# Kernel tuning notes

Hardware: AMD Instinct MI355X
Metric: run time of the kernel (lower is better)

Reference implementation:

```python
"""Hybrid streaming-encoder trunk with interleaved token mixers.

Layer i uses token mixer (i mod 3) on the pre-normalised residual stream:
  0 = S5 diagonal complex state-space mixer (64 groups of 16 channels, 64-dim state each) + GLU
  1 = differential attention (8 heads, rotary, block-causal chunk mask)
  2 = multi-scale causal pooling mixer (4 channel groups, windows 2/4/8/16)
Every layer is followed by a squared-ReLU MLP (4 * D_MODEL hidden). Pre-RMSNorm before every
sub-layer, plain residual adds, one final RMSNorm. All mixers are chunk-causal (CHUNK = 64).
Input  x: (BATCH, SEQ, D_MODEL) float32
Output y: (BATCH, SEQ, D_MODEL)
"""
import math
import jax
import jax.numpy as jnp
from jax import lax

D_MODEL = 1024
BATCH = 16
SEQ = 2048
DEPTH = 4

CHUNK = 64
N_MIXERS = 3
S5_GROUP = 16
S5_GROUPS = D_MODEL // S5_GROUP
S5_STATE = 64
S5_DT_MIN = 0.001
S5_DT_MAX = 0.1
DA_HEAD_DIM = 64
DA_HEADS = D_MODEL // (2 * DA_HEAD_DIM)
ROPE_THETA = 10000.0
Q_BLOCK = 128
POOL_WINDOWS = (2, 4, 8, 16)
POOL_GROUP = D_MODEL // len(POOL_WINDOWS)
D_FF = 4 * D_MODEL
EPS = 1e-6
N_S5 = (DEPTH + 2) // 3
N_DA = (DEPTH + 1) // 3
N_POOL = DEPTH // 3


def rmsnorm(x, g):
    xf = x.astype(jnp.float32)
    y = xf * lax.rsqrt(jnp.mean(xf * xf, axis=-1, keepdims=True) + EPS)
    return y * g.astype(jnp.float32)


def cmul(ar, ai, br, bi):
    return ar * br - ai * bi, ar * bi + ai * br


def s5_mixer(h, w_in, lam_re, lam_im, log_step, b_re, b_im, c_re, c_im, d_skip, w_gate, w_out):
    bsz, seq, _ = h.shape
    f32 = jnp.float32
    u = (h @ w_in).astype(f32)
    lr = jnp.minimum(lam_re.astype(f32), -1e-4)
    li = lam_im.astype(f32)
    dt = jnp.exp(log_step.astype(f32))[:, None]
    mag = jnp.exp(lr * dt)
    abar_re = mag * jnp.cos(li * dt)
    abar_im = mag * jnp.sin(li * dt)
    den = lr * lr + li * li
    nr = abar_re - 1.0
    f_re = (nr * lr + abar_im * li) / den
    f_im = (abar_im * lr - nr * li) / den
    bbar_re, bbar_im = cmul(f_re[..., None], f_im[..., None], b_re, b_im)
    n_chunks = seq // CHUNK
    ug = u.reshape(bsz, n_chunks, CHUNK, S5_GROUPS, S5_GROUP)
    ug = jnp.moveaxis(ug, 1, 0)
    a_re = jnp.broadcast_to(abar_re, (bsz, CHUNK, S5_GROUPS, S5_STATE))
    a_im = jnp.broadcast_to(abar_im, (bsz, CHUNK, S5_GROUPS, S5_STATE))

    def combine(e1, e2):
        a1r, a1i, b1r, b1i = e1
        a2r, a2i, b2r, b2i = e2
        ar, ai = cmul(a2r, a2i, a1r, a1i)
        br, bi = cmul(a2r, a2i, b1r, b1i)
        return ar, ai, br + b2r, bi + b2i

    def chunk_step(carry, u_c):
        h_re, h_im = carry
        bu_re = jnp.einsum('btgh,gph->btgp', u_c, bbar_re)
        bu_im = jnp.einsum('btgh,gph->btgp', u_c, bbar_im)
        pw_re, pw_im, xr, xi = lax.associative_scan(combine, (a_re, a_im, bu_re, bu_im), axis=1)
        cr, ci = cmul(pw_re, pw_im, h_re[:, None], h_im[:, None])
        xr = xr + cr
        xi = xi + ci
        y = jnp.einsum('btgp,ghp->btgh', xr, c_re) - jnp.einsum('btgp,ghp->btgh', xi, c_im)
        return (xr[:, -1], xi[:, -1]), y

    h0 = jnp.zeros((bsz, S5_GROUPS, S5_STATE), f32)
    _, ys = lax.scan(chunk_step, (h0, h0), ug)
    y = jnp.moveaxis(ys, 0, 1).reshape(bsz, seq, D_MODEL) + d_skip * u
    z = jax.nn.gelu(y)
    z = z * jax.nn.sigmoid(z @ w_gate)
    return z @ w_out


def apply_rope(t, cos, sin):
    half = t.shape[-1] // 2
    t1, t2 = t[..., :half], t[..., half:]
    c = cos[None, :, None, None, :]
    s = sin[None, :, None, None, :]
    return jnp.concatenate([t1 * c - t2 * s, t2 * c + t1 * s], axis=-1)


def diff_attn_mixer(h, w_qkv, lq1, lk1, lq2, lk2, subln, w_o, lam_init):
    bsz, seq, _ = h.shape
    f32 = jnp.float32
    qkv = h @ w_qkv
    q, k, v = jnp.split(qkv, 3, axis=-1)
    q = q.reshape(bsz, seq, DA_HEADS, 2, DA_HEAD_DIM).astype(f32)
    k = k.reshape(bsz, seq, DA_HEADS, 2, DA_HEAD_DIM).astype(f32)
    v = v.reshape(bsz, seq, DA_HEADS, 2 * DA_HEAD_DIM).astype(f32)
    pos = jnp.arange(seq, dtype=f32)
    inv_freq = ROPE_THETA ** (-jnp.arange(0, DA_HEAD_DIM, 2, dtype=f32) / DA_HEAD_DIM)
    ang = pos[:, None] * inv_freq[None, :]
    cos, sin = jnp.cos(ang), jnp.sin(ang)
    q = apply_rope(q, cos, sin) * (DA_HEAD_DIM ** -0.5)
    k = apply_rope(k, cos, sin)
    lam = (jnp.exp(jnp.sum(lq1.astype(f32) * lk1.astype(f32)))
           - jnp.exp(jnp.sum(lq2.astype(f32) * lk2.astype(f32))) + lam_init)
    n_blk = seq // Q_BLOCK
    qb = jnp.moveaxis(q.reshape(bsz, n_blk, Q_BLOCK, DA_HEADS, 2, DA_HEAD_DIM), 1, 0)
    k_chunk = jnp.arange(seq) // CHUNK

    def block(args):
        q_blk, j = args
        s = jnp.einsum('bqhmd,bkhmd->bhmqk', q_blk, k)
        q_chunk = (j * Q_BLOCK + jnp.arange(Q_BLOCK)) // CHUNK
        mask = k_chunk[None, :] <= q_chunk[:, None]
        p = jax.nn.softmax(jnp.where(mask, s, -jnp.inf), axis=-1)
        a = p[:, :, 0] - lam * p[:, :, 1]
        return jnp.einsum('bhqk,bkhe->bqhe', a, v)

    o = lax.map(block, (qb, jnp.arange(n_blk)))
    o = jnp.moveaxis(o, 0, 1).reshape(bsz, seq, DA_HEADS, 2 * DA_HEAD_DIM)
    o = o * lax.rsqrt(jnp.mean(o * o, axis=-1, keepdims=True) + EPS) * subln.astype(f32) * (1.0 - lam_init)
    return o.reshape(bsz, seq, D_MODEL) @ w_o


def pool_mixer(h, w_pool, scale):
    bsz, seq, _ = h.shape
    cs = jnp.cumsum(h, axis=1)
    t = jnp.arange(1, seq + 1, dtype=jnp.float32)[None, :, None]
    outs = []
    for g, w in enumerate(POOL_WINDOWS):
        sl = slice(g * POOL_GROUP, (g + 1) * POOL_GROUP)
        c = cs[..., sl]
        prev = jnp.pad(c, ((0, 0), (w, 0), (0, 0)))[:, :seq]
        mean = (c - prev) / jnp.minimum(t, float(w))
        outs.append(mean - h[..., sl])
    p = jnp.stack(outs, axis=2)
    y = jnp.einsum('bsgc,gcd->bsgd', p, w_pool).reshape(bsz, seq, D_MODEL)
    return y * scale


def sqrelu_mlp(h, w1, w2):
    return jnp.square(jax.nn.relu(h @ w1)) @ w2


def setup_inputs(seed: int = 0) -> dict:
    key = jax.random.key(seed)
    ks = iter(jax.random.split(key, 32))
    f32 = jnp.float32

    def nrm(shape, scale):
        return jax.random.normal(next(ks), shape, f32) * scale

    D, G, P, H = D_MODEL, S5_GROUPS, S5_STATE, S5_GROUP
    x = nrm((BATCH, SEQ, D), 1.0)
    norm_mix = 1.0 + nrm((DEPTH, D), 0.02)
    norm_mlp = 1.0 + nrm((DEPTH, D), 0.02)
    norm_final = 1.0 + nrm((D,), 0.02)
    s5_w_in = nrm((N_S5, D, D), D ** -0.5)
    s5_lam_re = -0.5 + nrm((N_S5, G, P), 0.01)
    s5_lam_im = math.pi * jnp.arange(P, dtype=f32) + nrm((N_S5, G, P), 0.01)
    s5_log_step = jax.random.uniform(next(ks), (N_S5, G), f32, math.log(S5_DT_MIN), math.log(S5_DT_MAX))
    s5_b_re = nrm((N_S5, G, P, H), (2 * H) ** -0.5)
    s5_b_im = nrm((N_S5, G, P, H), (2 * H) ** -0.5)
    s5_c_re = nrm((N_S5, G, H, P), 0.5)
    s5_c_im = nrm((N_S5, G, H, P), 0.5)
    s5_d = nrm((N_S5, D), 1.0)
    s5_w_gate = nrm((N_S5, D, D), D ** -0.5)
    s5_w_out = nrm((N_S5, D, D), D ** -0.5)
    da_w_qkv = nrm((N_DA, D, 3 * D), D ** -0.5)
    da_lam_q1 = nrm((N_DA, DA_HEAD_DIM), 0.1)
    da_lam_k1 = nrm((N_DA, DA_HEAD_DIM), 0.1)
    da_lam_q2 = nrm((N_DA, DA_HEAD_DIM), 0.1)
    da_lam_k2 = nrm((N_DA, DA_HEAD_DIM), 0.1)
    da_subln = 1.0 + nrm((N_DA, 2 * DA_HEAD_DIM), 0.02)
    da_w_o = nrm((N_DA, D, D), D ** -0.5)
    pool_w = nrm((N_POOL, len(POOL_WINDOWS), POOL_GROUP, POOL_GROUP), POOL_GROUP ** -0.5)
    pool_scale = 1.0 + nrm((N_POOL, D), 0.1)
    mlp_w1 = nrm((DEPTH, D, D_FF), D ** -0.5)
    mlp_w2 = nrm((DEPTH, D_FF, D), D_FF ** -0.5)
    return {'x': x, 'norm_mix': norm_mix, 'norm_mlp': norm_mlp, 'norm_final': norm_final,
            's5_w_in': s5_w_in, 's5_lam_re': s5_lam_re, 's5_lam_im': s5_lam_im, 's5_log_step': s5_log_step,
            's5_b_re': s5_b_re, 's5_b_im': s5_b_im, 's5_c_re': s5_c_re, 's5_c_im': s5_c_im, 's5_d': s5_d,
            's5_w_gate': s5_w_gate, 's5_w_out': s5_w_out,
            'da_w_qkv': da_w_qkv, 'da_lam_q1': da_lam_q1, 'da_lam_k1': da_lam_k1, 'da_lam_q2': da_lam_q2,
            'da_lam_k2': da_lam_k2, 'da_subln': da_subln, 'da_w_o': da_w_o,
            'pool_w': pool_w, 'pool_scale': pool_scale, 'mlp_w1': mlp_w1, 'mlp_w2': mlp_w2}


def reference(x, norm_mix, norm_mlp, norm_final,
              s5_w_in, s5_lam_re, s5_lam_im, s5_log_step, s5_b_re, s5_b_im, s5_c_re, s5_c_im, s5_d,
              s5_w_gate, s5_w_out,
              da_w_qkv, da_lam_q1, da_lam_k1, da_lam_q2, da_lam_k2, da_subln, da_w_o,
              pool_w, pool_scale, mlp_w1, mlp_w2):
    for i in range(DEPTH):
        kind, j = i % N_MIXERS, i // N_MIXERS
        h = rmsnorm(x, norm_mix[i])
        if kind == 0:
            m = s5_mixer(h, s5_w_in[j], s5_lam_re[j], s5_lam_im[j], s5_log_step[j], s5_b_re[j], s5_b_im[j],
                         s5_c_re[j], s5_c_im[j], s5_d[j], s5_w_gate[j], s5_w_out[j])
        elif kind == 1:
            lam_init = 0.8 - 0.6 * math.exp(-0.3 * i)
            m = diff_attn_mixer(h, da_w_qkv[j], da_lam_q1[j], da_lam_k1[j], da_lam_q2[j], da_lam_k2[j],
                                da_subln[j], da_w_o[j], lam_init)
        else:
            m = pool_mixer(h, pool_w[j], pool_scale[j])
        x = x + m.astype(x.dtype)
        h = rmsnorm(x, norm_mlp[i])
        x = x + sqrelu_mlp(h, mlp_w1[i], mlp_w2[i]).astype(x.dtype)
    return rmsnorm(x, norm_final).astype(x.dtype)
```

## Files before the change

### kernel.hip

```cpp
#include <hip/hip_runtime.h>
#include <hip/hip_cooperative_groups.h>
#include <cstdio>
#include <cstdint>
namespace cg = cooperative_groups;

#ifndef ONE_LAUNCH
#define ONE_LAUNCH 1
#endif
#ifndef ONLY_SUB
#define ONLY_SUB -1
#endif
#ifndef DIS_SUB
#define DIS_SUB -2
#endif
#define EN(x) ((ONLY_SUB < 0 || ONLY_SUB == (x)) && (x) != DIS_SUB)
#ifndef REP_MASK
#define REP_MASK 0ull
#endif
#ifndef SSM_GEMM
#define SSM_GEMM 1
#endif

#define LAS __attribute__((address_space(3)))
typedef unsigned short bf16_t;
// ... 2 lines not shown
typedef float f32x16 __attribute__((ext_vector_type(16)));
typedef unsigned u32x4 __attribute__((ext_vector_type(4)));
typedef unsigned u32x2 __attribute__((ext_vector_type(2)));

constexpr int NB = 16, SEQ = 2048, T = NB * SEQ, D = 1024, FF = 4096;
constexpr float EPS = 1e-6f;
constexpr size_t MiB = 1u << 20;
constexpr size_t WS_STATS = 464 * MiB;
constexpr size_t WS_ROPE = 2 * MiB;
constexpr size_t WS_MISC = 2 * MiB + 512 * 1024;
constexpr size_t WS_WIN = 3 * MiB, WS_WGATE = 7 * MiB, WS_WOUT = 11 * MiB;
constexpr size_t WS_WQK = 15 * MiB;
constexpr size_t WS_WV = 19 * MiB;
constexpr size_t WS_WO = 21 * MiB;
constexpr size_t WS_WPOOL = 23 * MiB;
constexpr size_t WS_W1 = 24 * MiB, WS_W2 = 56 * MiB;
constexpr size_t WS_WST = 88 * MiB;
constexpr size_t WS_WSO = 120 * MiB;
constexpr size_t WS_XB = 144 * MiB;
constexpr size_t WS_R = 208 * MiB;
constexpr size_t WS_END = 468 * MiB;
constexpr size_t WS_RSD = WS_MISC + 65536;
constexpr size_t WS_BAR = WS_MISC + 409600;
constexpr size_t WS_APW = WS_MISC + 262144;

__device__ __forceinline__ unsigned cvt_pk_bf16(float lo, float hi) { unsigned r; asm volatile("v_cvt_pk_bf16_f32 %0, %1, %2" : "=v"(r) : "v"(lo), "v"(hi)); return r; }
__device__ __forceinline__ float bf2f(unsigned short b) { return __uint_as_float(((unsigned)b) << 16); }
__device__ __forceinline__ float bflo(unsigned w) { return __uint_as_float(w << 16); }
__device__ __forceinline__ float bfhi(unsigned w) { return __uint_as_float(w & 0xffff0000u); }
__device__ __forceinline__ unsigned short f2bf(float f) { unsigned u = __float_as_uint(f); return (unsigned short)((u + 0x7fffu + ((u >> 16) & 1u)) >> 16); }
__device__ __forceinline__ float gelu_tanh(float y) { const float a = 1.5957691216f * (y + 0.044715f * y * y * y); return y / (1.f + __expf(-a)); }
__device__ __forceinline__ float sigmoidf_(float a) { return 1.f / (1.f + __expf(-a)); }
#define GAS __attribute__((address_space(1)))
typedef GAS u32x4 g_u32x4; typedef GAS u32x2 g_u32x2; typedef GAS f32x4 g_f32x4; typedef GAS float g_f32;
__device__ __forceinline__ u32x4 gld16(const void* p) { return *(const g_u32x4*)p; }
__device__ __forceinline__ f32x4 gldf4(const void* p) { return *(const g_f32x4*)p; }
__device__ __forceinline__ void gst16(void* p, u32x4 v) { *(g_u32x4*)p = v; }
__device__ __forceinline__ void gst16nt(void* p, u32x4 v) { __builtin_nontemporal_store(v, (g_u32x4*)p); }
__device__ __forceinline__ void gstf(void* p, float v) { *(g_f32*)p = v; }
__device__ __forceinline__ f32x4 gldf4nt(const void* p) { return __builtin_nontemporal_load((const g_f32x4*)p); }
__device__ __forceinline__ float red4(float s) {
    { auto rr = __builtin_amdgcn_permlane16_swap(__float_as_uint(s), __float_as_uint(s), false, false); s = __uint_as_float(rr[0]) + __uint_as_float(rr[1]); }
    { auto rr = __builtin_amdgcn_permlane32_swap(__float_as_uint(s), __float_as_uint(s), false, false); s = __uint_as_float(rr[0]) + __uint_as_float(rr[1]); }
    return s; }
__device__ __forceinline__ float rstd_of(const float* ss, int row) { const g_f32x4* p = (const g_f32x4*)(ss + (size_t)row * 16); const f32x4 a = p[0], b = p[1], c = p[2], d = p[3];
    const float s = ((a[0] + a[1]) + (a[2] + a[3])) + ((b[0] + b[1]) + (b[2] + b[3])) + (((c[0] + c[1]) + (c[2] + c[3])) + ((d[0] + d[1]) + (d[2] + d[3]))); return rsqrtf(s * (1.0f / 1024.0f) + EPS); }
// ... 176 lines not shown
#pragma unroll
                for (int m = 0; m < 4; ++m) { const int row = row0 + ai * HALF + m * 16; gst16(O + (size_t)row * T + c, pack8(acc[ai][bj][m][0] * r0, acc[ai][bj][m][1] * r1)); } }
    }
};
struct EpiSsmOut {
    static constexpr bool PERM = true, AFTER_DRAIN = false;
    const bf16_t* AUG; bf16_t* Z; const float* dsk;
    __device__ __forceinline__ void operator()(EPI_ARGS) const {
        const int row0 = u.om * BM + wr * 64 + fr, col0 = wc * 32 + 8 * fq; const int g = u.pn;
        const f32x4 d0 = gldf4(dsk + g * 16 + (col0 & 15)), d1 = gldf4(dsk + g * 16 + (col0 & 15) + 4);
        u32x4 un0 = gld16(AUG + (size_t)row0 * 256 + col0), un1 = gld16(AUG + (size_t)row0 * 256 + col0 + HALF);
#pragma unroll
        for (int idx = 0; idx < 8; ++idx) { const int ai = idx >> 2, m = idx & 3, row = row0 + ai * HALF + m * 16; const u32x4 uc[2] = {un0, un1};
            if (idx < 7) { const int rn = row0 + ((idx + 1) >> 2) * HALF + ((idx + 1) & 3) * 16; un0 = gld16(AUG + (size_t)rn * 256 + col0); un1 = gld16(AUG + (size_t)rn * 256 + col0 + HALF); }
#pragma unroll
            for (int bj = 0; bj < 2; ++bj) { const int c = col0 + bj * HALF; const u32x4 uw = uc[bj];
                f32x4 v0 = acc[ai][bj][m][0], v1 = acc[ai][bj][m][1];
                v0[0] = gelu_tanh(v0[0] + d0[0] * bflo(uw.x)); v0[1] = gelu_tanh(v0[1] + d0[1] * bfhi(uw.x)); v0[2] = gelu_tanh(v0[2] + d0[2] * bflo(uw.y)); v0[3] = gelu_tanh(v0[3] + d0[3] * bfhi(uw.y));
                v1[0] = gelu_tanh(v1[0] + d1[0] * bflo(uw.z)); v1[1] = gelu_tanh(v1[1] + d1[1] * bfhi(uw.z)); v1[2] = gelu_tanh(v1[2] + d1[2] * bflo(uw.w)); v1[3] = gelu_tanh(v1[3] + d1[3] * bfhi(uw.w));
                gst16(Z + (size_t)row * 256 + c, pack8(v0, v1)); } }
    }
};

template <class Epi, size_t KSA = 128, int KSPLIT = 0, bool ALIGN_EPI = true, bool SP2 = true, bool A_NT = false>
__device__ __forceinline__ void gemm_phase(const int tid, LAS unsigned char* lds, const Opnd oa, const Opnd ob, const int K, const Order& S, const Epi& E) {
    const int wid = __builtin_amdgcn_readfirstlane(tid >> 6), lane = tid & 63, wr = wid >> 2, wc = wid & 3, fr = lane & 15, fq = lane >> 4;
    const int nt = K / BK;
    unsigned voffA[2], voffB[2];
#pragma unroll
    for (int i = 0; i < 2; ++i) { int R, C; stage_rc(tid * 16 + i * 8192, R, C); const int Rb = Epi::PERM ? ((R & ~31) + perm32(R & 31)) : R;
        voffA[i] = (unsigned)R * oa.rowB + (unsigned)(C >> 4) * oa.c16B + (unsigned)(C & 15) * 2u; voffB[i] = (unsigned)Rb * ob.rowB + (unsigned)(C >> 4) * ob.c16B + (unsigned)(C & 15) * 2u; }
    const size_t hA = oa.hstep, hB = ob.hstep;
    const unsigned ldsw = (unsigned)wid * 1024u;
    const int aoff = lds_byte(wr * 64 + fr, fq * 8), boff = lds_byte(wc * 32 + fr, fq * 8);
#define PG8_SA(b, h) (((b) * 2 + (h)) * HTB)
#define PG8_SB(b, h) ((4 + (b) * 2 + (h)) * HTB)
    constexpr int AUXA = A_NT ? 2 : 0;
#define PG8_STAGEX(bufoff, gbase, voff, AUX) do { _Pragma("unroll") for (int _i = 0; _i < 2; ++_i) \
        __builtin_amdgcn_global_load_lds((const unsigned*)((const char*)(gbase) + (voff)[_i]), (LAS unsigned*)(lds + (bufoff) + ldsw + _i * 8192), 16, 0, AUX); } while (0)
#define PG8_STAGE(bufoff, gbase, voff) PG8_STAGEX(bufoff, gbase, voff, 0)
#define PG8_LDA(dst, b, h) do { _Pragma("unroll") for (int m = 0; m < 4; ++m) _Pragma("unroll") for (int k = 0; k < 2; ++k) dst[m][k] = *(const LAS bf16x8*)(lds + PG8_SA(b, h) + aoff + m * 2048 + k * 1024); } while (0)
#define PG8_LDB(dst, b, h) do { _Pragma("unroll") for (int n = 0; n < 2; ++n) _Pragma("unroll") for (int k = 0; k < 2; ++k) dst[n][k] = *(const LAS bf16x8*)(lds + PG8_SB(b, h) + boff + n * 2048 + k * 1024); } while (0)
#define PG8_MMA(ai, bj, At, Bt) do { __builtin_amdgcn_s_setprio(1); _Pragma("unroll") for (int m = 0; m < 4; ++m) _Pragma("unroll") for (int n = 0; n < 2; ++n) _Pragma("unroll") for (int k = 0; k < 2; ++k) \
        acc[ai][bj][m][n] = __builtin_amdgcn_mfma_f32_16x16x32_bf16(Bt[n][k], At[m][k], acc[ai][bj][m][n], 0, 0, 0); __builtin_amdgcn_s_setprio(0); } while (0)
#define PG8_WAIT_V(n) asm volatile("s_waitcnt vmcnt(" #n ")" ::: "memory")
#define PG8_WAIT_L(n) asm volatile("s_waitcnt lgkmcnt(" #n ")" ::: "memory")
#define PG8_BAR __builtin_amdgcn_s_barrier()
#define PG8_SCHED __builtin_amdgcn_sched_barrier(0)
    Unit cur, nxt; int ui = 0;
    if (!S.next(0, cur)) return;
    f32x4 acc[2][2][4][2];
#pragma unroll
    for (int a = 0; a < 2; ++a)
#pragma unroll
        for (int b = 0; b < 2; ++b)
#pragma unroll
            for (int m = 0; m < 4; ++m)
#pragma unroll
                for (int n = 0; n < 2; ++n) acc[a][b][m][n] = (f32x4){0.f, 0.f, 0.f, 0.f};
    bf16x8 At[4][2], B0[2][2], B1[2][2];
    const char* cA = oa.base + (size_t)cur.pm * oa.tstep; const char* cB = ob.base + (size_t)cur.pn * ob.tstep; const char* cA2 = oa.base2 + (size_t)cur.pm * oa.tstep;
    constexpr size_t kA1 = KSA, kB1 = 128;
#define PG8_ATILE(c, c2, t) ((KSPLIT > 0 && (t) >= KSPLIT) ? (c2) + (size_t)((t) - KSPLIT) * KSA : (c) + (size_t)(t) * KSA)
    if constexpr (SP2) {
        PG8_STAGE(PG8_SB(0, 0), cB, voffB); PG8_STAGE(PG8_SB(0, 1), cB + hB, voffB); PG8_STAGEX(PG8_SA(0, 0), cA, voffA, AUXA); PG8_STAGEX(PG8_SA(0, 1), cA + hA, voffA, AUXA);
        if (wr == 1) PG8_BAR;
        PG8_WAIT_V(2); PG8_BAR;
        PG8_STAGE(PG8_SB(1, 0), cB + kB1, voffB); PG8_STAGEX(PG8_SA(1, 0), cA + kA1, voffA, AUXA); PG8_STAGE(PG8_SB(1, 1), cB + hB + kB1, voffB);
        PG8_WAIT_V(6); PG8_BAR;
    } else {
        PG8_STAGE(PG8_SB(0, 0), cB, voffB); PG8_STAGEX(PG8_SA(0, 0), cA, voffA, AUXA); PG8_STAGE(PG8_SB(0, 1), cB + hB, voffB); PG8_STAGEX(PG8_SA(0, 1), cA + hA, voffA, AUXA);
        if (wr == 1) PG8_BAR;
        PG8_WAIT_V(4); PG8_BAR;
        PG8_STAGE(PG8_SB(1, 0), cB + kB1, voffB); PG8_STAGEX(PG8_SA(1, 0), cA + kA1, voffA, AUXA); PG8_STAGE(PG8_SB(1, 1), cB + hB + kB1, voffB);
        PG8_WAIT_V(6); PG8_BAR;
    }
    for (;;) {
        const bool has_next = S.next(ui + 1, nxt);
        const char* nA = has_next ? oa.base + (size_t)nxt.pm * oa.tstep : cA; const char* nA2 = has_next ? oa.base2 + (size_t)nxt.pm * oa.tstep : cA2; const char* nB = has_next ? ob.base + (size_t)nxt.pn * ob.tstep : cB;
#pragma nounroll
        for (int t = 0; t < nt; t += 2) {
            const bool last = (t == nt - 2);
            const char* a1 = PG8_ATILE(cA, cA2, t + 1);
            const char* a2 = last ? nA : PG8_ATILE(cA, cA2, t + 2); const char* b2 = last ? nB : cB + (size_t)(t + 2) * 128;
            const char* a3 = last ? nA + kA1 : PG8_ATILE(cA, cA2, t + 3); const char* b3 = b2 + kB1;
            if constexpr (SP2) {
            PG8_LDB(B0, 0, 0); PG8_LDB(B1, 0, 1); PG8_SCHED; PG8_LDA(At, 0, 0); PG8_STAGEX(PG8_SA(1, 1), a1 + hA, voffA, AUXA);
            PG8_WAIT_V(8); PG8_WAIT_L(0); PG8_BAR; PG8_MMA(0, 0, At, B0); PG8_MMA(0, 1, At, B1); PG8_BAR; PG8_SCHED;
            PG8_LDA(At, 0, 1); PG8_STAGE(PG8_SB(0, 0), b2, voffB); PG8_STAGE(PG8_SB(0, 1), b2 + hB, voffB); PG8_STAGEX(PG8_SA(0, 0), a2, voffA, AUXA);
            PG8_WAIT_V(8); PG8_WAIT_L(0); PG8_BAR; PG8_MMA(1, 0, At, B0); PG8_MMA(1, 1, At, B1); PG8_BAR; PG8_SCHED;
            PG8_LDB(B0, 1, 0); PG8_LDB(B1, 1, 1); PG8_SCHED; PG8_LDA(At, 1, 0); PG8_STAGEX(PG8_SA(0, 1), a2 + hA, voffA, AUXA);
            PG8_WAIT_V(8); PG8_WAIT_L(0); PG8_BAR; PG8_MMA(0, 0, At, B0); PG8_MMA(0, 1, At, B1); PG8_BAR; PG8_SCHED;
            PG8_LDA(At, 1, 1); PG8_STAGE(PG8_SB(1, 0), b3, voffB); PG8_STAGE(PG8_SB(1, 1), b3 + hB, voffB); PG8_STAGEX(PG8_SA(1, 0), a3, voffA, AUXA);
            PG8_WAIT_V(8); PG8_WAIT_L(0); PG8_BAR; PG8_MMA(1, 0, At, B0); PG8_MMA(1, 1, At, B1); PG8_BAR; PG8_SCHED;
            } else {
            PG8_LDB(B0, 0, 0); PG8_SCHED; PG8_LDA(At, 0, 0); PG8_STAGEX(PG8_SA(1, 1), a1 + hA, voffA, AUXA);
            PG8_WAIT_L(8); PG8_BAR; PG8_WAIT_L(0); PG8_MMA(0, 0, At, B0); PG8_BAR; PG8_SCHED;
            PG8_LDB(B1, 0, 1); PG8_STAGE(PG8_SB(0, 0), b2, voffB);
            PG8_BAR; PG8_WAIT_L(0); PG8_MMA(0, 1, At, B1); PG8_BAR;
            PG8_LDA(At, 0, 1); PG8_STAGEX(PG8_SA(0, 0), a2, voffA, AUXA);
            PG8_BAR; PG8_WAIT_L(0); PG8_MMA(1, 0, At, B0); PG8_BAR; PG8_SCHED;
            PG8_STAGE(PG8_SB(0, 1), b2 + hB, voffB);
            PG8_WAIT_V(6); PG8_BAR; PG8_MMA(1, 1, At, B1); PG8_BAR;
            PG8_LDB(B0, 1, 0); PG8_SCHED; PG8_LDA(At, 1, 0); PG8_STAGEX(PG8_SA(0, 1), a2 + hA, voffA, AUXA);
            PG8_WAIT_L(8); PG8_BAR; PG8_WAIT_L(0); PG8_MMA(0, 0, At, B0); PG8_BAR; PG8_SCHED;
            PG8_LDB(B1, 1, 1); PG8_STAGE(PG8_SB(1, 0), b3, voffB);
            PG8_BAR; PG8_WAIT_L(0); PG8_MMA(0, 1, At, B1); PG8_BAR;
            PG8_LDA(At, 1, 1); PG8_STAGEX(PG8_SA(1, 0), a3, voffA, AUXA);
            PG8_BAR; PG8_WAIT_L(0); PG8_MMA(1, 0, At, B0); PG8_BAR; PG8_SCHED;
            PG8_STAGE(PG8_SB(1, 1), b3 + hB, voffB);
            PG8_WAIT_V(6); PG8_BAR; PG8_MMA(1, 1, At, B1); PG8_BAR;
            }
        }
        if constexpr (ALIGN_EPI) { if (wr == 0) PG8_BAR; }
        if constexpr (!Epi::AFTER_DRAIN) E(acc, cur, wr, wc, fr, fq);
        if (!has_next) break;
#pragma unroll
        for (int a = 0; a < 2; ++a)
#pragma unroll
            for (int b = 0; b < 2; ++b)
#pragma unroll
                for (int m = 0; m < 4; ++m)
#pragma unroll
                    for (int n = 0; n < 2; ++n) acc[a][b][m][n] = (f32x4){0.f, 0.f, 0.f, 0.f};
        cur = nxt; cA = nA; cA2 = nA2; cB = nB; ++ui;
        if constexpr (ALIGN_EPI) { if (wr == 1) PG8_BAR; }
    }
    PG8_WAIT_V(0);
    if constexpr (!ALIGN_EPI) { if (wr == 0) PG8_BAR; }
    PG8_BAR;
    if constexpr (Epi::AFTER_DRAIN) E.fused(acc, cur, wr, wc, fr, fq, lds, tid);
#undef PG8_ATILE
#undef PG8_SA
#undef PG8_SB
#undef PG8_STAGE
#undef PG8_STAGEX
#undef PG8_LDA
#undef PG8_LDB
#undef PG8_MMA
#undef PG8_WAIT_V
#undef PG8_WAIT_L
#undef PG8_BAR
#undef PG8_SCHED
}
}

#define XB_TMO      128
#define XB_XCNT(j)  (256  + 64 * (j))
#define XB_XSUB(j)  (1280 + 64 * (j))
#define XB_XGEN(j)  (2304 + 64 * (j))
#define XB_TOP      3328
#define XB_TOPGEN   3392
#define XCD_BAR_WORDS 3456
#define XB_SPIN_CAP (1u << 18)

__device__ __forceinline__ unsigned xb_ld(unsigned* p)              { return __hip_atomic_load(p, __ATOMIC_RELAXED, __HIP_MEMORY_SCOPE_AGENT); }
__device__ __forceinline__ unsigned xb_add(unsigned* p, unsigned v) { return __hip_atomic_fetch_add(p, v, __ATOMIC_RELAXED, __HIP_MEMORY_SCOPE_AGENT); }
__device__ __forceinline__ unsigned xb_xcc_id() { return (unsigned)__builtin_amdgcn_s_getreg((3 << 11) | 20) & 0xFu; }
#define XB_SPIN(cond, bar) do { unsigned _sp = 0; while (cond) { __builtin_amdgcn_s_sleep(1); \
// ... 32 lines not shown
        unsigned nloc = b.st[0], nx = b.st[1];
        if (nloc == 0u) { xcd_barrier_complete(bar, b.x, nloc, nx); b.st[0] = nloc; b.st[1] = nx; }
        const unsigned old = xb_add(&bar[XB_XSUB(b.x)], 1u);
        const unsigned gen = old / nloc;
        if (old + 1u == (gen + 1u) * nloc) {
            __builtin_amdgcn_fence(__ATOMIC_RELEASE, "agent");
            asm volatile("s_waitcnt vmcnt(0)" ::: "memory");
            const unsigned og = xb_add(&bar[XB_TOP], 1u);
            const unsigned tg = og / nx;
            if (og + 1u == (tg + 1u) * nx) xb_add(&bar[XB_TOPGEN], 1u);
            else XB_SPIN(xb_ld(&bar[XB_TOPGEN]) == tg, bar);
            __builtin_amdgcn_fence(__ATOMIC_ACQUIRE, "agent");
            xb_add(&bar[XB_XGEN(b.x)], 1u);
            asm volatile("s_waitcnt vmcnt(0)" ::: "memory");
        } else {
            XB_SPIN(xb_ld(&bar[XB_XGEN(b.x)]) == gen, bar);
            __builtin_amdgcn_fence(__ATOMIC_ACQUIRE, "agent");
            asm volatile("s_waitcnt vmcnt(0)" ::: "memory");
        }
    }
    __syncthreads();
}


struct Args {
    const float* in[26];
    float* out; unsigned char* ws;
    int ph_lo, ph_hi;
};
enum { I_X = 0, I_NMIX, I_NMLP, I_NFIN, I_S5WIN, I_S5LRE, I_S5LIM, I_S5STEP, I_S5BRE, I_S5BIM, I_S5CRE, I_S5CIM, I_S5D, I_S5WG, I_S5WO,
       I_DAQKV, I_DALQ1, I_DALK1, I_DALQ2, I_DALK2, I_DASUB, I_DAWO, I_POOLW, I_POOLS, I_W1, I_W2 };

constexpr int LDS_BYTES = 147456;
constexpr float LAM_INIT = 0.35550906f;
constexpr float QSCALE = 0.125f * 1.4426950408889634f;

struct Ctx { LAS unsigned char* lds; const Args* a; int tid, lane, wave, G, bid; };

__device__ __forceinline__ void transpose_item(const float* W, int K, int ldw, int k0, int n0, bf16_t* WT, int dstmode, int dst0, const float* ks, int ksmask, float kmul, const float* ns, bool usens, LAS float* scr, int lane) {
    const int l15 = lane & 15, l4 = lane >> 4;
    const f32x4 nq = *(const f32x4*)(ns + (n0 & 255) + l15 * 4); const float ns0 = usens ? nq[0] : 1.f, ns1 = usens ? nq[1] : 1.f, ns2 = usens ? nq[2] : 1.f, ns3 = usens ? nq[3] : 1.f;
#pragma unroll
    for (int i = 0; i < 16; ++i) { const int k = 4 * i + l4; f32x4 v = gldf4nt(W + (size_t)(k0 + k) * ldw + n0 + l15 * 4);
        const float sc = ks ? kmul * ks[(k0 + k) & ksmask] : kmul;
        LAS float* d = scr + k * 65 + l15 * 4; d[0] = v[0] * sc * ns0; d[1] = v[1] * sc * ns1; d[2] = v[2] * sc * ns2; d[3] = v[3] * sc * ns3; }
    asm volatile("s_waitcnt lgkmcnt(0)" ::: "memory");
// ... 279 lines not shown
            sum[0] += bflo(v.x) * r; sum[1] += bfhi(v.x) * r; sum[2] += bflo(v.y) * r; sum[3] += bfhi(v.y) * r; sum[4] += bflo(v.z) * r; sum[5] += bfhi(v.z) * r; sum[6] += bflo(v.w) * r; sum[7] += bfhi(v.w) * r; }
#pragma nounroll
        for (int d4 = 0; d4 < 32; d4 += 4) {
            u32x4 vc[4], vo[4];
#pragma unroll
            for (int q = 0; q < 4; ++q) { const int dt = d4 + q; vc[q] = gld16(xb + (size_t)(t0 + dt) * D + c0); const int to = dt - w; vo[q] = gld16(xb + (size_t)(t0 + (to >= hstart ? to : dt)) * D + c0); }
#pragma unroll
            for (int q = 0; q < 4; ++q) { const int dt = d4 + q, pos = pos0 + dt; const float r = rl[sg * 32 + 16 + dt];
                float xv[8] = {bflo(vc[q].x) * r, bfhi(vc[q].x) * r, bflo(vc[q].y) * r, bfhi(vc[q].y) * r, bflo(vc[q].z) * r, bfhi(vc[q].z) * r, bflo(vc[q].w) * r, bfhi(vc[q].w) * r};
#pragma unroll
                for (int k = 0; k < 8; ++k) sum[k] += xv[k];
                if (dt - w >= hstart) { const float ro = rl[sg * 32 + 16 + dt - w];
                    sum[0] -= bflo(vo[q].x) * ro; sum[1] -= bfhi(vo[q].x) * ro; sum[2] -= bflo(vo[q].y) * ro; sum[3] -= bfhi(vo[q].y) * ro; sum[4] -= bflo(vo[q].z) * ro; sum[5] -= bfhi(vo[q].z) * ro; sum[6] -= bflo(vo[q].w) * ro; sum[7] -= bfhi(vo[q].w) * ro; }
                const float inv = 1.f / (float)(pos + 1 < w ? pos + 1 : w); u32x4 ow;
                ow.x = cvt_pk_bf16(sum[0] * inv - xv[0], sum[1] * inv - xv[1]); ow.y = cvt_pk_bf16(sum[2] * inv - xv[2], sum[3] * inv - xv[3]);
                ow.z = cvt_pk_bf16(sum[4] * inv - xv[4], sum[5] * inv - xv[5]); ow.w = cvt_pk_bf16(sum[6] * inv - xv[6], sum[7] * inv - xv[7]);
                gst16(P + ((size_t)g * T + t0 + dt) * 256 + (c0 & 255), ow); }
        }
    }
    __syncthreads();
}

__device__ __forceinline__ void final_norm(const Ctx& F, float* out, const bf16_t* xb, const float* ss, const float* gfin) {
    const int gw = F.bid * 8 + F.wave, NGW = F.G * 8;
    for (int m = gw; m < T; m += NGW) { const float rs = rstd_of(ss, m); g_f32x4* orow = (g_f32x4*)(out + (size_t)m * D) + F.lane; const g_u32x2* xr = (const g_u32x2*)(xb + (size_t)m * D) + F.lane; const g_f32x4* gr = (const g_f32x4*)gfin + F.lane;
        u32x2 w[4]; f32x4 g[4];
#pragma unroll
        for (int j = 0; j < 4; ++j) { w[j] = xr[64 * j]; g[j] = gr[64 * j]; }
#pragma unroll
        for (int j = 0; j < 4; ++j) { f32x4 v = {bflo(w[j].x) * rs * g[j][0], bfhi(w[j].x) * rs * g[j][1], bflo(w[j].y) * rs * g[j][2], bfhi(w[j].y) * rs * g[j][3]}; orow[64 * j] = v; } }
}

enum { PH_PRO = 0,
       PH_L0_U, PH_L0_SST, PH_L0_SOUT, PH_L0_GATE, PH_L0_OUT, PH_L0_UP, PH_L0_DOWN,
       PH_L1_QKV, PH_L1_VT, PH_L1_ATT, PH_L1_WO, PH_L1_UP, PH_L1_DOWN,
       PH_L2_PREP, PH_L2_POOL, PH_L2_UP, PH_L2_DOWN,
       PH_L3_U, PH_L3_SST, PH_L3_SOUT, PH_L3_GATE, PH_L3_OUT, PH_L3_UP, PH_L3_DOWN,
       PH_FIN, PH_COUNT };

__global__ void __launch_bounds__(512, 2) fwd_kernel(Args args) {
    extern __shared__ __attribute__((aligned(16))) unsigned char lds_raw[];
    Ctx F; F.lds = (LAS unsigned char*)lds_raw; F.a = &args;
    volatile LAS unsigned* bst = (volatile LAS unsigned*)(F.lds + 140032);
    if (threadIdx.x < 4) bst[threadIdx.x] = 0u;
    __syncthreads();
    XcdBarrier xbar = xcd_barrier_post((unsigned*)(args.ws + WS_BAR), bst);
    for (int phx = args.ph_lo * 2; phx < args.ph_hi * 2; ++phx) {
        const int ph = phx >> 1; if ((phx & 1) && !((REP_MASK >> ph) & 1ull)) continue;
        { int tid = threadIdx.x; asm volatile("" : "+v"(tid)); F.tid = tid; F.lane = tid & 63; F.wave = __builtin_amdgcn_readfirstlane(tid >> 6);
          int bid = blockIdx.x, G = gridDim.x; asm volatile("" : "+s"(bid), "+s"(G)); F.bid = bid; F.G = G; }
        unsigned char* ws = args.ws; asm volatile("" : "+s"(ws));
        float* stats = (float*)(ws + WS_STATS); bf16_t* xb = (bf16_t*)(ws + WS_XB); unsigned char* R = ws + WS_R;
        int layer = -1, sub = -1;
        if (ph >= PH_L0_U && ph <= PH_L0_DOWN) { layer = 0; const int k = ph - PH_L0_U; sub = k == 0 ? 0 : k == 1 ? 12 : k == 2 ? 14 : k - 1; }
        else if (ph >= PH_L1_QKV && ph <= PH_L1_DOWN) { layer = 1; const int k = ph - PH_L1_QKV; sub = k == 0 ? 6 : k == 1 ? 11 : k == 2 ? 7 : k == 3 ? 8 : k == 4 ? 4 : 5; }
        else if (ph >= PH_L2_PREP && ph <= PH_L2_DOWN) { layer = 2; const int k = ph - PH_L2_PREP; sub = k == 0 ? 9 : k == 1 ? 10 : k == 2 ? 4 : 5; }
        else if (ph >= PH_L3_U && ph <= PH_L3_DOWN) { layer = 3; const int k = ph - PH_L3_U; sub = k == 0 ? 0 : k == 1 ? 12 : k == 2 ? 14 : k - 1; }
        const int j = layer == 3 ? 1 : 0;
        const float* ss_mix = stats;
        const float* ss_mlp = stats + (size_t)16 * T;
        float* ss_next = stats;

        if (ph == PH_PRO) { if (EN(20)) prologue(F); }
        else if (ph == PH_FIN) { if (EN(21)) final_norm(F, args.out, xb, stats, args.in[I_NFIN]); }
        else if (sub == 0 && EN(0)) {
            pg8::Order S; S.init_std(T, D, F.G, F.bid);
            pg8::EpiScaleBf16<0, 1> E{(bf16_t*)R, (size_t)D, ss_mix};
            pg8::gemm_phase(F.tid, F.lds, pg8::mk_opnd(xb, D), pg8::mk_opnd(ws + WS_WIN + (size_t)j * 2 * MiB, D), D, S, E);
        } else if (sub == 12 && EN(12)) {
            pg8::EpiScan E{(bf16_t*)(R + 64 * MiB), (const f32x4*)(ws + WS_APW) + j * 4096};
#pragma nounroll
            for (int L = F.bid; L < 256; L += F.G) {
                pg8::Order S; S.init_grp(256, 4, 0, 0, 1 << 20, L);
                pg8::gemm_phase(F.tid, F.lds, pg8::mk_opnd(R, 512), pg8::mk_opnd(ws + WS_WST + (size_t)j * 16 * MiB, 512), 512, S, E); }
        } else if (sub == 14 && EN(14)) {
            pg8::Order S; S.init_grp(512, 8, 0, 0, F.G, F.bid);
            pg8::Opnd oa = pg8::mk_opnd(R, 256); oa.base2 = (const char*)(R + 64 * MiB);
            pg8::EpiSsmOut E{(const bf16_t*)R, (bf16_t*)(R + 192 * MiB), args.in[I_S5D] + j * D};
            pg8::gemm_phase<pg8::EpiSsmOut, 128, 4>(F.tid, F.lds, oa, pg8::mk_opnd(ws + WS_WSO + (size_t)j * 12 * MiB, 384), 384, S, E);
        } else if (sub == 2 && EN(2)) {
            pg8::Order S; S.init_std(T, D, F.G, F.bid);
            pg8::Opnd oa; oa.base = (const char*)(R + 192 * MiB); oa.base2 = oa.base; oa.tstep = 8192; oa.hstep = 4096; oa.rowB = 32; oa.c16B = (unsigned)T * 32u;
            pg8::EpiGate<1> E{(const bf16_t*)(R + 192 * MiB), (bf16_t*)R};
            pg8::gemm_phase<pg8::EpiGate<1>, (size_t)4 * T * 32>(F.tid, F.lds, oa, pg8::mk_opnd(ws + WS_WGATE + (size_t)j * 2 * MiB, D), D, S, E);
        } else if ((sub == 3 || sub == 8 || sub == 5 || sub == 10) && EN(3)) {
            pg8::Order S; if (sub == 10) S.init_grp(512, 128, 128, 1, F.G, F.bid); else S.init_std(T, D, F.G, F.bid);
            const unsigned char* Aop = sub == 8 ? R + 192 * MiB : R;
            const unsigned char* Bop = sub == 3 ? ws + WS_WOUT + (size_t)j * 2 * MiB : sub == 8 ? ws + WS_WO : sub == 10 ? ws + WS_WPOOL : ws + WS_W2 + (size_t)layer * 8 * MiB;
            const int K = sub == 5 ? FF : sub == 10 ? 256 : D;
            pg8::EpiRes E{xb, sub == 5 ? ss_next : (float*)ss_mlp};
            if (sub == 5) pg8::gemm_phase<pg8::EpiRes, 128, 0, true, true, true>(F.tid, F.lds, pg8::mk_opnd(Aop, K), pg8::mk_opnd(Bop, K), K, S, E);
            else pg8::gemm_phase(F.tid, F.lds, pg8::mk_opnd(Aop, K), pg8::mk_opnd(Bop, K), K, S, E);
        } else if (sub == 4 && EN(4)) {
            pg8::Order S; S.init_std(T, FF, F.G, F.bid);
            pg8::EpiScaleBf16<1, 0> E{(bf16_t*)R, (size_t)FF, ss_mlp};
            pg8::gemm_phase(F.tid, F.lds, pg8::mk_opnd(xb, D), pg8::mk_opnd(ws + WS_W1 + (size_t)layer * 8 * MiB, D), D, S, E);
        } else if (sub == 6 && EN(6)) {
            pg8::Order S; S.init_std(T, 2 * D, F.G, F.bid);
            pg8::EpiQK E{(bf16_t*)R, (bf16_t*)(R + 64 * MiB), ss_mix, (const float*)(ws + WS_ROPE), (const float*)(ws + WS_ROPE) + SEQ * 32, QSCALE};
            pg8::gemm_phase(F.tid, F.lds, pg8::mk_opnd(xb, D), pg8::mk_opnd(ws + WS_WQK, D), D, S, E);
        } else if (sub == 11 && EN(11)) {
            pg8::Order S; S.init_std(D, T, F.G, F.bid);
            pg8::EpiVT E{(bf16_t*)(R + 128 * MiB), ss_mix, F.lds + 131072};
            pg8::gemm_phase(F.tid, F.lds, pg8::mk_opnd(ws + WS_WV, D), pg8::mk_opnd(xb, D), D, S, E);
        } else if (sub == 7 && EN(7)) {
#ifndef NO_ATT
            att::phase(F, (const bf16_t*)R, (const bf16_t*)(R + 64 * MiB), (const bf16_t*)(R + 128 * MiB), (bf16_t*)(R + 192 * MiB), ((const float*)(ws + WS_MISC))[0]);
#endif
        } else if (sub == 9 && EN(9)) {
            pool_prep(F, xb, ss_mix, (bf16_t*)R);
        }
        if (phx + 1 < args.ph_hi * 2 && !(ph == PH_L1_QKV && args.ph_hi - args.ph_lo > 1)) { if (args.ph_hi > 4096) cg::this_grid().sync(); xcd_barrier(xbar); }
    }
}

extern "C" void kernel_launch(void* const* d_in, const int* in_sizes, int n_in, void* d_out, int out_size, void* d_ws, size_t ws_size, hipStream_t stream) {
    static int grid = 0;
    if (grid == 0) {
        if (n_in != 26 || out_size != T * D || ws_size < WS_END) { fprintf(stderr, "kernel_launch: unexpected problem (n_in %d out %d ws %zu)\n", n_in, out_size, ws_size); grid = -1; return; }
        int dev = 0, cus = 0, per_cu = 0;
        (void)hipGetDevice(&dev); (void)hipDeviceGetAttribute(&cus, hipDeviceAttributeMultiprocessorCount, dev);
        (void)hipFuncSetAttribute((const void*)fwd_kernel, hipFuncAttributeMaxDynamicSharedMemorySize, LDS_BYTES);
        (void)hipOccupancyMaxActiveBlocksPerMultiprocessor(&per_cu, (const void*)fwd_kernel, 512, LDS_BYTES);
        if (per_cu < 1) { fprintf(stderr, "kernel_launch: occupancy query says %d blocks per CU\n", per_cu); per_cu = 1; }
        (void)hipGetLastError();
        grid = cus * 1;
    }
    if (grid < 0) return;
    Args a{};
    for (int i = 0; i < 26; ++i) a.in[i] = (const float*)d_in[i];
    a.out = (float*)d_out; a.ws = (unsigned char*)d_ws;
    (void)hipMemsetAsync((unsigned char*)d_ws + WS_BAR, 0, XCD_BAR_WORDS * 4, stream);
#if ONE_LAUNCH
    a.ph_lo = 0; a.ph_hi = PH_COUNT;
    void* kargs[] = {&a};
    hipError_t e = hipLaunchCooperativeKernel((const void*)fwd_kernel, dim3(grid), dim3(512), kargs, LDS_BYTES, stream);
    if (e != hipSuccess) fprintf(stderr, "cooperative launch failed: %s (grid %d)\n", hipGetErrorString(e), grid);
#else
    for (int ph = 0; ph < PH_COUNT; ++ph) { a.ph_lo = ph; a.ph_hi = ph + 1; hipLaunchKernelGGL(fwd_kernel, dim3(grid), dim3(512), LDS_BYTES, stream, a); }
#endif
}
```

Baseline: 3.596 ms.

## Use XCD-local barriers at row-local phase seams instead of full grid barriers

Adds a barrier variant that, at phase boundaries where each XCD's blocks only consume rows produced by the same XCD, synchronises only within the XCD and skips the global top-level rendezvous. A per-block bitmask in the barrier area detects whether the block-to-XCD mapping is a clean 256-block round-robin, and local mode is enabled only then. The final norm is remapped so each block handles rows owned by its XCD. The change also drops the nontemporal A-load option and the replay-mask loop. The risk is a race if any marked seam actually reads data produced on another XCD, or if the mapping assumption is violated.

```diff
diff --git a/kernel.hip b/kernel.hip
--- a/kernel.hip
+++ b/kernel.hip
@@ -48,6 +48,7 @@
 constexpr size_t WS_END = 468 * MiB;
 constexpr size_t WS_RSD = WS_MISC + 65536;
 constexpr size_t WS_BAR = WS_MISC + 409600;
+constexpr size_t WS_XTAB = WS_MISC + 8192;
 constexpr size_t WS_APW = WS_MISC + 262144;
 
 __device__ __forceinline__ unsigned cvt_pk_bf16(float lo, float hi) { unsigned r; asm volatile("v_cvt_pk_bf16_f32 %0, %1, %2" : "=v"(r) : "v"(lo), "v"(hi)); return r; }
@@ -270,7 +271,7 @@
     }
 };
 
-template <class Epi, size_t KSA = 128, int KSPLIT = 0, bool ALIGN_EPI = true, bool SP2 = true, bool A_NT = false>
+template <class Epi, size_t KSA = 128, int KSPLIT = 0, bool ALIGN_EPI = true, bool SP2 = true>
 __device__ __forceinline__ void gemm_phase(const int tid, LAS unsigned char* lds, const Opnd oa, const Opnd ob, const int K, const Order& S, const Epi& E) {
     const int wid = __builtin_amdgcn_readfirstlane(tid >> 6), lane = tid & 63, wr = wid >> 2, wc = wid & 3, fr = lane & 15, fq = lane >> 4;
     const int nt = K / BK;
@@ -283,10 +284,8 @@
     const int aoff = lds_byte(wr * 64 + fr, fq * 8), boff = lds_byte(wc * 32 + fr, fq * 8);
 #define PG8_SA(b, h) (((b) * 2 + (h)) * HTB)
 #define PG8_SB(b, h) ((4 + (b) * 2 + (h)) * HTB)
-    constexpr int AUXA = A_NT ? 2 : 0;
-#define PG8_STAGEX(bufoff, gbase, voff, AUX) do { _Pragma("unroll") for (int _i = 0; _i < 2; ++_i) \
-        __builtin_amdgcn_global_load_lds((const unsigned*)((const char*)(gbase) + (voff)[_i]), (LAS unsigned*)(lds + (bufoff) + ldsw + _i * 8192), 16, 0, AUX); } while (0)
-#define PG8_STAGE(bufoff, gbase, voff) PG8_STAGEX(bufoff, gbase, voff, 0)
+#define PG8_STAGE(bufoff, gbase, voff) do { _Pragma("unroll") for (int _i = 0; _i < 2; ++_i) \
+        __builtin_amdgcn_global_load_lds((const unsigned*)((const char*)(gbase) + (voff)[_i]), (LAS unsigned*)(lds + (bufoff) + ldsw + _i * 8192), 16, 0, 0); } while (0)
 #define PG8_LDA(dst, b, h) do { _Pragma("unroll") for (int m = 0; m < 4; ++m) _Pragma("unroll") for (int k = 0; k < 2; ++k) dst[m][k] = *(const LAS bf16x8*)(lds + PG8_SA(b, h) + aoff + m * 2048 + k * 1024); } while (0)
 #define PG8_LDB(dst, b, h) do { _Pragma("unroll") for (int n = 0; n < 2; ++n) _Pragma("unroll") for (int k = 0; k < 2; ++k) dst[n][k] = *(const LAS bf16x8*)(lds + PG8_SB(b, h) + boff + n * 2048 + k * 1024); } while (0)
 #define PG8_MMA(ai, bj, At, Bt) do { __builtin_amdgcn_s_setprio(1); _Pragma("unroll") for (int m = 0; m < 4; ++m) _Pragma("unroll") for (int n = 0; n < 2; ++n) _Pragma("unroll") for (int k = 0; k < 2; ++k) \
@@ -311,16 +310,16 @@
     constexpr size_t kA1 = KSA, kB1 = 128;
 #define PG8_ATILE(c, c2, t) ((KSPLIT > 0 && (t) >= KSPLIT) ? (c2) + (size_t)((t) - KSPLIT) * KSA : (c) + (size_t)(t) * KSA)
     if constexpr (SP2) {
-        PG8_STAGE(PG8_SB(0, 0), cB, voffB); PG8_STAGE(PG8_SB(0, 1), cB + hB, voffB); PG8_STAGEX(PG8_SA(0, 0), cA, voffA, AUXA); PG8_STAGEX(PG8_SA(0, 1), cA + hA, voffA, AUXA);
+        PG8_STAGE(PG8_SB(0, 0), cB, voffB); PG8_STAGE(PG8_SB(0, 1), cB + hB, voffB); PG8_STAGE(PG8_SA(0, 0), cA, voffA); PG8_STAGE(PG8_SA(0, 1), cA + hA, voffA);
         if (wr == 1) PG8_BAR;
         PG8_WAIT_V(2); PG8_BAR;
-        PG8_STAGE(PG8_SB(1, 0), cB + kB1, voffB); PG8_STAGEX(PG8_SA(1, 0), cA + kA1, voffA, AUXA); PG8_STAGE(PG8_SB(1, 1), cB + hB + kB1, voffB);
+        PG8_STAGE(PG8_SB(1, 0), cB + kB1, voffB); PG8_STAGE(PG8_SA(1, 0), cA + kA1, voffA); PG8_STAGE(PG8_SB(1, 1), cB + hB + kB1, voffB);
         PG8_WAIT_V(6); PG8_BAR;
     } else {
-        PG8_STAGE(PG8_SB(0, 0), cB, voffB); PG8_STAGEX(PG8_SA(0, 0), cA, voffA, AUXA); PG8_STAGE(PG8_SB(0, 1), cB + hB, voffB); PG8_STAGEX(PG8_SA(0, 1), cA + hA, voffA, AUXA);
+        PG8_STAGE(PG8_SB(0, 0), cB, voffB); PG8_STAGE(PG8_SA(0, 0), cA, voffA); PG8_STAGE(PG8_SB(0, 1), cB + hB, voffB); PG8_STAGE(PG8_SA(0, 1), cA + hA, voffA);
         if (wr == 1) PG8_BAR;
         PG8_WAIT_V(4); PG8_BAR;
-        PG8_STAGE(PG8_SB(1, 0), cB + kB1, voffB); PG8_STAGEX(PG8_SA(1, 0), cA + kA1, voffA, AUXA); PG8_STAGE(PG8_SB(1, 1), cB + hB + kB1, voffB);
+        PG8_STAGE(PG8_SB(1, 0), cB + kB1, voffB); PG8_STAGE(PG8_SA(1, 0), cA + kA1, voffA); PG8_STAGE(PG8_SB(1, 1), cB + hB + kB1, voffB);
         PG8_WAIT_V(6); PG8_BAR;
     }
     for (;;) {
@@ -333,28 +332,28 @@
             const char* a2 = last ? nA : PG8_ATILE(cA, cA2, t + 2); const char* b2 = last ? nB : cB + (size_t)(t + 2) * 128;
             const char* a3 = last ? nA + kA1 : PG8_ATILE(cA, cA2, t + 3); const char* b3 = b2 + kB1;
             if constexpr (SP2) {
-            PG8_LDB(B0, 0, 0); PG8_LDB(B1, 0, 1); PG8_SCHED; PG8_LDA(At, 0, 0); PG8_STAGEX(PG8_SA(1, 1), a1 + hA, voffA, AUXA);
+            PG8_LDB(B0, 0, 0); PG8_LDB(B1, 0, 1); PG8_SCHED; PG8_LDA(At, 0, 0); PG8_STAGE(PG8_SA(1, 1), a1 + hA, voffA);
             PG8_WAIT_V(8); PG8_WAIT_L(0); PG8_BAR; PG8_MMA(0, 0, At, B0); PG8_MMA(0, 1, At, B1); PG8_BAR; PG8_SCHED;
-            PG8_LDA(At, 0, 1); PG8_STAGE(PG8_SB(0, 0), b2, voffB); PG8_STAGE(PG8_SB(0, 1), b2 + hB, voffB); PG8_STAGEX(PG8_SA(0, 0), a2, voffA, AUXA);
+            PG8_LDA(At, 0, 1); PG8_STAGE(PG8_SB(0, 0), b2, voffB); PG8_STAGE(PG8_SB(0, 1), b2 + hB, voffB); PG8_STAGE(PG8_SA(0, 0), a2, voffA);
             PG8_WAIT_V(8); PG8_WAIT_L(0); PG8_BAR; PG8_MMA(1, 0, At, B0); PG8_MMA(1, 1, At, B1); PG8_BAR; PG8_SCHED;
-            PG8_LDB(B0, 1, 0); PG8_LDB(B1, 1, 1); PG8_SCHED; PG8_LDA(At, 1, 0); PG8_STAGEX(PG8_SA(0, 1), a2 + hA, voffA, AUXA);
+            PG8_LDB(B0, 1, 0); PG8_LDB(B1, 1, 1); PG8_SCHED; PG8_LDA(At, 1, 0); PG8_STAGE(PG8_SA(0, 1), a2 + hA, voffA);
             PG8_WAIT_V(8); PG8_WAIT_L(0); PG8_BAR; PG8_MMA(0, 0, At, B0); PG8_MMA(0, 1, At, B1); PG8_BAR; PG8_SCHED;
-            PG8_LDA(At, 1, 1); PG8_STAGE(PG8_SB(1, 0), b3, voffB); PG8_STAGE(PG8_SB(1, 1), b3 + hB, voffB); PG8_STAGEX(PG8_SA(1, 0), a3, voffA, AUXA);
+            PG8_LDA(At, 1, 1); PG8_STAGE(PG8_SB(1, 0), b3, voffB); PG8_STAGE(PG8_SB(1, 1), b3 + hB, voffB); PG8_STAGE(PG8_SA(1, 0), a3, voffA);
             PG8_WAIT_V(8); PG8_WAIT_L(0); PG8_BAR; PG8_MMA(1, 0, At, B0); PG8_MMA(1, 1, At, B1); PG8_BAR; PG8_SCHED;
             } else {
-            PG8_LDB(B0, 0, 0); PG8_SCHED; PG8_LDA(At, 0, 0); PG8_STAGEX(PG8_SA(1, 1), a1 + hA, voffA, AUXA);
+            PG8_LDB(B0, 0, 0); PG8_SCHED; PG8_LDA(At, 0, 0); PG8_STAGE(PG8_SA(1, 1), a1 + hA, voffA);
             PG8_WAIT_L(8); PG8_BAR; PG8_WAIT_L(0); PG8_MMA(0, 0, At, B0); PG8_BAR; PG8_SCHED;
             PG8_LDB(B1, 0, 1); PG8_STAGE(PG8_SB(0, 0), b2, voffB);
             PG8_BAR; PG8_WAIT_L(0); PG8_MMA(0, 1, At, B1); PG8_BAR;
-            PG8_LDA(At, 0, 1); PG8_STAGEX(PG8_SA(0, 0), a2, voffA, AUXA);
+            PG8_LDA(At, 0, 1); PG8_STAGE(PG8_SA(0, 0), a2, voffA);
             PG8_BAR; PG8_WAIT_L(0); PG8_MMA(1, 0, At, B0); PG8_BAR; PG8_SCHED;
             PG8_STAGE(PG8_SB(0, 1), b2 + hB, voffB);
             PG8_WAIT_V(6); PG8_BAR; PG8_MMA(1, 1, At, B1); PG8_BAR;
-            PG8_LDB(B0, 1, 0); PG8_SCHED; PG8_LDA(At, 1, 0); PG8_STAGEX(PG8_SA(0, 1), a2 + hA, voffA, AUXA);
+            PG8_LDB(B0, 1, 0); PG8_SCHED; PG8_LDA(At, 1, 0); PG8_STAGE(PG8_SA(0, 1), a2 + hA, voffA);
             PG8_WAIT_L(8); PG8_BAR; PG8_WAIT_L(0); PG8_MMA(0, 0, At, B0); PG8_BAR; PG8_SCHED;
             PG8_LDB(B1, 1, 1); PG8_STAGE(PG8_SB(1, 0), b3, voffB);
             PG8_BAR; PG8_WAIT_L(0); PG8_MMA(0, 1, At, B1); PG8_BAR;
-            PG8_LDA(At, 1, 1); PG8_STAGEX(PG8_SA(1, 0), a3, voffA, AUXA);
+            PG8_LDA(At, 1, 1); PG8_STAGE(PG8_SA(1, 0), a3, voffA);
             PG8_BAR; PG8_WAIT_L(0); PG8_MMA(1, 0, At, B0); PG8_BAR; PG8_SCHED;
             PG8_STAGE(PG8_SB(1, 1), b3 + hB, voffB);
             PG8_WAIT_V(6); PG8_BAR; PG8_MMA(1, 1, At, B1); PG8_BAR;
@@ -382,7 +381,6 @@
 #undef PG8_SA
 #undef PG8_SB
 #undef PG8_STAGE
-#undef PG8_STAGEX
 #undef PG8_LDA
 #undef PG8_LDB
 #undef PG8_MMA
@@ -461,6 +459,38 @@
     __syncthreads();
 }
 
+
+__device__ __forceinline__ void xcd_barrier2(const XcdBarrier& b, const bool local) {
+    asm volatile("s_waitcnt vmcnt(0)" ::: "memory");
+    __syncthreads();
+    if (threadIdx.x == 0) {
+        unsigned* bar = b.bar;
+        __builtin_amdgcn_s_waitcnt(0);
+        unsigned nloc = b.st[0], nx = b.st[1]; const bool first = nloc == 0u;
+        if (first) { xcd_barrier_complete(bar, b.x, nloc, nx); b.st[0] = nloc; b.st[1] = nx; }
+        const unsigned old = xb_add(&bar[XB_XSUB(b.x)], 1u);
+        const unsigned gen = old / nloc;
+        if (old + 1u == (gen + 1u) * nloc) {
+            if (!local) {
+                __builtin_amdgcn_fence(__ATOMIC_RELEASE, "agent");
+                asm volatile("s_waitcnt vmcnt(0)" ::: "memory");
+                const unsigned og = xb_add(&bar[XB_TOP], 1u);
+                const unsigned tg = og / nx;
+                if (og + 1u == (tg + 1u) * nx) xb_add(&bar[XB_TOPGEN], 1u);
+                else XB_SPIN(xb_ld(&bar[XB_TOPGEN]) == tg, bar);
+            }
+            __builtin_amdgcn_fence(__ATOMIC_ACQUIRE, "agent");
+            xb_add(&bar[XB_XGEN(b.x)], 1u);
+            asm volatile("s_waitcnt vmcnt(0)" ::: "memory");
+        } else {
+            XB_SPIN(xb_ld(&bar[XB_XGEN(b.x)]) == gen, bar);
+            __builtin_amdgcn_fence(__ATOMIC_ACQUIRE, "agent");
+            asm volatile("s_waitcnt vmcnt(0)" ::: "memory");
+        }
+        if (first) { const unsigned m = xb_ld(&bar[64]) & 0xffu; b.st[2] = (m != 0u && (m & (m - 1u)) == 0u && gridDim.x == 256u) ? 1u : 2u; }
+    }
+    __syncthreads();
+}
 
 struct Args {
     const float* in[26];
@@ -786,8 +816,8 @@
 }
 
 __device__ __forceinline__ void final_norm(const Ctx& F, float* out, const bf16_t* xb, const float* ss, const float* gfin) {
-    const int gw = F.bid * 8 + F.wave, NGW = F.G * 8;
-    for (int m = gw; m < T; m += NGW) { const float rs = rstd_of(ss, m); g_f32x4* orow = (g_f32x4*)(out + (size_t)m * D) + F.lane; const g_u32x2* xr = (const g_u32x2*)(xb + (size_t)m * D) + F.lane; const g_f32x4* gr = (const g_f32x4*)gfin + F.lane;
+    const bool loc = F.G == 256; const int gw = loc ? (F.bid & 7) * 4096 + (F.bid >> 3) * 128 + F.wave * 16 : F.bid * 8 + F.wave, NGW = loc ? 1 : F.G * 8, mend = loc ? gw + 16 : T;
+    for (int m = gw; m < mend; m += NGW) { const float rs = rstd_of(ss, m); g_f32x4* orow = (g_f32x4*)(out + (size_t)m * D) + F.lane; const g_u32x2* xr = (const g_u32x2*)(xb + (size_t)m * D) + F.lane; const g_f32x4* gr = (const g_f32x4*)gfin + F.lane;
         u32x2 w[4]; f32x4 g[4];
 #pragma unroll
         for (int j = 0; j < 4; ++j) { w[j] = xr[64 * j]; g[j] = gr[64 * j]; }
@@ -809,11 +839,15 @@
     if (threadIdx.x < 4) bst[threadIdx.x] = 0u;
     __syncthreads();
     XcdBarrier xbar = xcd_barrier_post((unsigned*)(args.ws + WS_BAR), bst);
-    for (int phx = args.ph_lo * 2; phx < args.ph_hi * 2; ++phx) {
-        const int ph = phx >> 1; if ((phx & 1) && !((REP_MASK >> ph) & 1ull)) continue;
+    if (threadIdx.x == 0) (void)__hip_atomic_fetch_or((unsigned*)(args.ws + WS_BAR) + 64, 1u << ((xbar.x - blockIdx.x) & 7u), __ATOMIC_RELAXED, __HIP_MEMORY_SCOPE_AGENT);
+    constexpr unsigned LOCAL_SEAMS = (1u << PH_L0_SOUT) | (1u << PH_L0_GATE) | (1u << PH_L0_OUT) | (1u << PH_L0_UP) | (1u << PH_L0_DOWN) | (1u << PH_L1_VT) | (1u << PH_L1_ATT) | (1u << PH_L1_WO) | (1u << PH_L1_UP)
+                                   | (1u << PH_L2_UP) | (1u << PH_L2_DOWN) | (1u << PH_L3_SOUT) | (1u << PH_L3_GATE) | (1u << PH_L3_OUT) | (1u << PH_L3_UP) | (1u << PH_L3_DOWN);
+#pragma nounroll
+    for (int ph = args.ph_lo; ph < args.ph_hi; ++ph) {
         { int tid = threadIdx.x; asm volatile("" : "+v"(tid)); F.tid = tid; F.lane = tid & 63; F.wave = __builtin_amdgcn_readfirstlane(tid >> 6);
-          int bid = blockIdx.x, G = gridDim.x; asm volatile("" : "+s"(bid), "+s"(G)); F.bid = bid; F.G = G; }
-        unsigned char* ws = args.ws; asm volatile("" : "+s"(ws));
+          int bid = blockIdx.x, G = gridDim.x; asm volatile("" : "+v"(bid), "+v"(G)); F.bid = __builtin_amdgcn_readfirstlane(bid); F.G = __builtin_amdgcn_readfirstlane(G); }
+        unsigned char* ws; { int lo = (int)(unsigned)(uintptr_t)args.ws, hi = (int)(unsigned)((uintptr_t)args.ws >> 32); asm volatile("" : "+v"(lo), "+v"(hi));
+          ws = (unsigned char*)(((uintptr_t)(unsigned)__builtin_amdgcn_readfirstlane(hi) << 32) | (uintptr_t)(unsigned)__builtin_amdgcn_readfirstlane(lo)); }
         float* stats = (float*)(ws + WS_STATS); bf16_t* xb = (bf16_t*)(ws + WS_XB); unsigned char* R = ws + WS_R;
         int layer = -1, sub = -1;
         if (ph >= PH_L0_U && ph <= PH_L0_DOWN) { layer = 0; const int k = ph - PH_L0_U; sub = k == 0 ? 0 : k == 1 ? 12 : k == 2 ? 14 : k - 1; }
@@ -853,8 +887,7 @@
             const unsigned char* Bop = sub == 3 ? ws + WS_WOUT + (size_t)j * 2 * MiB : sub == 8 ? ws + WS_WO : sub == 10 ? ws + WS_WPOOL : ws + WS_W2 + (size_t)layer * 8 * MiB;
             const int K = sub == 5 ? FF : sub == 10 ? 256 : D;
             pg8::EpiRes E{xb, sub == 5 ? ss_next : (float*)ss_mlp};
-            if (sub == 5) pg8::gemm_phase<pg8::EpiRes, 128, 0, true, true, true>(F.tid, F.lds, pg8::mk_opnd(Aop, K), pg8::mk_opnd(Bop, K), K, S, E);
-            else pg8::gemm_phase(F.tid, F.lds, pg8::mk_opnd(Aop, K), pg8::mk_opnd(Bop, K), K, S, E);
+            pg8::gemm_phase(F.tid, F.lds, pg8::mk_opnd(Aop, K), pg8::mk_opnd(Bop, K), K, S, E);
         } else if (sub == 4 && EN(4)) {
             pg8::Order S; S.init_std(T, FF, F.G, F.bid);
             pg8::EpiScaleBf16<1, 0> E{(bf16_t*)R, (size_t)FF, ss_mlp};
@@ -874,7 +907,11 @@
         } else if (sub == 9 && EN(9)) {
             pool_prep(F, xb, ss_mix, (bf16_t*)R);
         }
-        if (phx + 1 < args.ph_hi * 2 && !(ph == PH_L1_QKV && args.ph_hi - args.ph_lo > 1)) { if (args.ph_hi > 4096) cg::this_grid().sync(); xcd_barrier(xbar); }
+        if (ph + 1 < args.ph_hi && ph != PH_L1_QKV) {
+            if (args.ph_hi > 4096) cg::this_grid().sync();
+            const unsigned fl = (unsigned)__builtin_amdgcn_readfirstlane((int)bst[2]);
+            xcd_barrier2(xbar, fl == 1u && ((LOCAL_SEAMS >> ph) & 1u));
+        }
     }
 }
 
@@ -895,12 +932,8 @@
     for (int i = 0; i < 26; ++i) a.in[i] = (const float*)d_in[i];
     a.out = (float*)d_out; a.ws = (unsigned char*)d_ws;
     (void)hipMemsetAsync((unsigned char*)d_ws + WS_BAR, 0, XCD_BAR_WORDS * 4, stream);
-#if ONE_LAUNCH
     a.ph_lo = 0; a.ph_hi = PH_COUNT;
     void* kargs[] = {&a};
     hipError_t e = hipLaunchCooperativeKernel((const void*)fwd_kernel, dim3(grid), dim3(512), kargs, LDS_BYTES, stream);
     if (e != hipSuccess) fprintf(stderr, "cooperative launch failed: %s (grid %d)\n", hipGetErrorString(e), grid);
-#else
-    for (int ph = 0; ph < PH_COUNT; ++ph) { a.ph_lo = ph; a.ph_hi = ph + 1; hipLaunchKernelGGL(fwd_kernel, dim3(grid), dim3(512), LDS_BYTES, stream, a); }
-#endif
-}
+}
```

Result: faster. 3.379 ms (-6.0%).
